# Optimization experiments

Measured on AMD Instinct MI355X. Metric: run time of the kernel, lower is better.

Reference implementation:

```python
import functools
import jax, jax.numpy as jnp
from jax import lax

D_MODEL = 1024
BATCH = 32
SEQ = 256
DEPTH = 1
DEC_BATCH = 8
DEC_SEQ = 1024
PAST_LEN = 256

GRID_W = 64
N_HEADS = 8
N_KV_HEADS = 2
HEAD_DIM = 64
GROUP = N_HEADS // N_KV_HEADS
ATTN_W = N_HEADS * HEAD_DIM
KV_W = N_KV_HEADS * HEAD_DIM
WINDOW = 128
ATTN_SCALE = HEAD_DIM ** -0.5
ROPE_BASE = 10000.0
ROPE_PAIRS_AXIS = HEAD_DIM // 4
D_RNN = 512
N_RNN_BLOCKS = 8
RNN_BLOCK = D_RNN // N_RNN_BLOCKS
CONV_W = 4
CONV_LEFT = 2
RG_C = 8.0
D_MIX = ATTN_W + D_RNN
D_IN = ATTN_W + 2 * KV_W + 2 * D_RNN
N_MOD = 6
PEER_HEADS = 8
N_KEYS = 128
N_EXPERTS = N_KEYS * N_KEYS
PEER_DQ = 256
PEER_TOPK = 16
PEER_BLOCK = 128
EPS = 1e-6


def rms_norm(x, g):
    xf = x.astype(jnp.float32)
    y = xf * lax.rsqrt(jnp.mean(xf * xf, axis=-1, keepdims=True) + EPS)
    return (y * g.astype(jnp.float32)).astype(x.dtype)


def modulated_norm(x, g, shift, scale):
    return rms_norm(x, g) * (1 + scale) + shift


def adaln_mods(cvec, w_mod, b_mod):
    m = jnp.einsum('...d,de->...e', jax.nn.silu(cvec), w_mod) + b_mod
    return jnp.split(m, N_MOD, axis=-1)


def centred_dwconv(x, conv_w, conv_b):
    S = x.shape[1]
    xp = jnp.pad(x, ((0, 0), (CONV_LEFT, CONV_W - 1 - CONV_LEFT), (0, 0)))
    y = conv_b
    for j in range(CONV_W):
        y = y + xp[:, j:j + S] * conv_w[j]
    return y


def mixer_inputs(h, w_in, conv_w, conv_b):
    B, S = h.shape[:2]
    p = jnp.einsum('bsd,dp->bsp', h, w_in)
    q, k, v, xr, yg = jnp.split(p, [ATTN_W, ATTN_W + KV_W, ATTN_W + 2 * KV_W, ATTN_W + 2 * KV_W + D_RNN], axis=-1)
    q = q.reshape(B, S, N_HEADS, HEAD_DIM)
    k = k.reshape(B, S, N_KV_HEADS, HEAD_DIM)
    v = v.reshape(B, S, N_KV_HEADS, HEAD_DIM)
    xr = centred_dwconv(xr, conv_w, conv_b)
    return q, k, v, xr, yg


def block_diag(x, w):
    xb = x.reshape(x.shape[:-1] + (N_RNN_BLOCKS, RNN_BLOCK))
    return jnp.einsum('bsnc,ncd->bsnd', xb, w).reshape(x.shape)


def _lin_combine(left, right):
    a1, b1 = left
    a2, b2 = right
    return (a1 * a2, a2 * b1 + b2)


def rglru_direction(xr, w_a, b_a, w_i, b_i, lam, h0, reverse):
    xf = xr.astype(jnp.float32)
    r = jax.nn.sigmoid(block_diag(xf, w_a) + b_a)
    gi = jax.nn.sigmoid(block_diag(xf, w_i) + b_i)
    log_a = -RG_C * r * jax.nn.softplus(-lam.astype(jnp.float32))
    a = jnp.exp(log_a)
    b = jnp.sqrt(-jnp.expm1(2.0 * log_a)) * gi * xf
    a_cum, b_cum = lax.associative_scan(_lin_combine, (a, b), reverse=reverse, axis=1)
    return a_cum * h0[:, None, :].astype(jnp.float32) + b_cum


def rglru_mixer(xr, yg, rg_w_a, rg_b_a, rg_w_i, rg_b_i, rg_lambda, h0_f, h0_b):
    hf = rglru_direction(xr, rg_w_a[0], rg_b_a[0], rg_w_i[0], rg_b_i[0], rg_lambda[0], h0_f, False)
    hb = rglru_direction(xr, rg_w_a[1], rg_b_a[1], rg_w_i[1], rg_b_i[1], rg_lambda[1], h0_b, True)
    o = ((hf + hb) * jax.nn.gelu(yg.astype(jnp.float32))).astype(xr.dtype)
    return o, hf[:, -1], hb[:, 0]


def axial_rope(rows):
    row = jnp.repeat(jnp.arange(rows, dtype=jnp.float32), GRID_W)
    col = jnp.tile(jnp.arange(GRID_W, dtype=jnp.float32), rows)
    inv = ROPE_BASE ** (-jnp.arange(ROPE_PAIRS_AXIS, dtype=jnp.float32) / ROPE_PAIRS_AXIS)
    ang = jnp.concatenate([row[:, None] * inv, col[:, None] * inv], axis=-1)
    return jnp.cos(ang), jnp.sin(ang)


def apply_rope(x, cos, sin):
    xf = x.astype(jnp.float32)
    c = cos[None, :, None, :]
    s = sin[None, :, None, :]
    x1, x2 = xf[..., :HEAD_DIM // 2], xf[..., HEAD_DIM // 2:]
    return jnp.concatenate([x1 * c - x2 * s, x2 * c + x1 * s], axis=-1).astype(x.dtype)


def context_attention(q, k, v, sink):
    B, S = q.shape[:2]
    qg = q.reshape(B, S, N_KV_HEADS, GROUP, HEAD_DIM)
    s = jnp.einsum('bqkgd,bckd->bkgqc', qg, k).astype(jnp.float32) * ATTN_SCALE
    sk = jnp.broadcast_to(sink.astype(jnp.float32).reshape(1, N_KV_HEADS, GROUP, 1, 1), s.shape[:-1] + (1,))
    p = jax.nn.softmax(jnp.concatenate([s, sk], axis=-1), axis=-1)[..., :-1]
    o = jnp.einsum('bkgqc,bckd->bqkgd', p.astype(v.dtype), v)
    return o.reshape(B, S, ATTN_W)


def band_blocks(t, nb):
    B = t.shape[0]
    tp = jnp.pad(t, ((0, 0), (WINDOW, WINDOW), (0, 0), (0, 0))).reshape(B, nb + 2, WINDOW, N_KV_HEADS, HEAD_DIM)
    return jnp.concatenate([tp[:, :-2], tp[:, 1:-1], tp[:, 2:]], axis=2)


def latent_attention(q, k, v, sink, *, cos, sin, k_ctx, v_ctx):
    B, S = q.shape[:2]
    nb = S // WINDOW
    q = apply_rope(q, cos, sin)
    k = apply_rope(k, cos, sin)
    qb = q.reshape(B, nb, WINDOW, N_KV_HEADS, GROUP, HEAD_DIM)
    k_band = band_blocks(k, nb)
    v_band = band_blocks(v, nb)
    s_band = jnp.einsum('bnqkgd,bnckd->bkgnqc', qb, k_band).astype(jnp.float32) * ATTN_SCALE
    s_ctx = jnp.einsum('bnqkgd,bckd->bkgnqc', qb, k_ctx).astype(jnp.float32) * ATTN_SCALE
    blk = jnp.arange(nb)[:, None, None]
    qpos = blk * WINDOW + jnp.arange(WINDOW)[None, :, None]
    kpos = (blk - 1) * WINDOW + jnp.arange(3 * WINDOW)[None, None, :]
    mask = (jnp.abs(qpos - kpos) <= WINDOW) & (kpos >= 0) & (kpos < S)
    s_band = jnp.where(mask, s_band, -jnp.inf)
    sk = jnp.broadcast_to(sink.astype(jnp.float32).reshape(1, N_KV_HEADS, GROUP, 1, 1, 1), s_ctx.shape[:-1] + (1,))
    p = jax.nn.softmax(jnp.concatenate([s_band, s_ctx, sk], axis=-1), axis=-1)
    n_band = 3 * WINDOW
    n_ctx = k_ctx.shape[1]
    p_band = p[..., :n_band].astype(v.dtype)
    p_ctx = p[..., n_band:n_band + n_ctx].astype(v.dtype)
    o = (jnp.einsum('bkgnqc,bnckd->bnqkgd', p_band, v_band)
         + jnp.einsum('bkgnqc,bckd->bnqkgd', p_ctx, v_ctx))
    return o.reshape(B, S, ATTN_W)


def peer(h, w_query, sub_keys, u_tab, v_tab):
    B, S, D = h.shape
    xt = h.reshape((B * S) // PEER_BLOCK, PEER_BLOCK, D)

    def retrieve(xb):
        q = jnp.einsum('td,dhq->thq', xb, w_query)
        q1, q2 = jnp.split(q, 2, axis=-1)
        s1 = jnp.einsum('thq,hkq->thk', q1, sub_keys[:, 0]).astype(jnp.float32)
        s2 = jnp.einsum('thq,hkq->thk', q2, sub_keys[:, 1]).astype(jnp.float32)
        v1, i1 = lax.top_k(s1, PEER_TOPK)
        v2, i2 = lax.top_k(s2, PEER_TOPK)
        cand = (v1[..., :, None] + v2[..., None, :]).reshape(PEER_BLOCK, PEER_HEADS, PEER_TOPK * PEER_TOPK)
        cid = (i1[..., :, None] * N_KEYS + i2[..., None, :]).reshape(PEER_BLOCK, PEER_HEADS, PEER_TOPK * PEER_TOPK)
        best, pos = lax.top_k(cand, PEER_TOPK)
        eid = jnp.take_along_axis(cid, pos, axis=-1)
        g = jax.nn.softmax(best, axis=-1)
        u = jnp.take(u_tab, eid, axis=0)
        act = jax.nn.gelu(jnp.einsum('td,thkd->thk', xb, u).astype(jnp.float32))
        vv = jnp.take(v_tab, eid, axis=0)
        return jnp.einsum('thk,thkd->td', (g * act).astype(vv.dtype), vv)

    return lax.map(retrieve, xt).reshape(B, S, D)


def trunk_layer(x, mods, lw, attend, h0_f, h0_b):
    (g_mix, g_ffn, w_in, conv_w, conv_b, rg_w_a, rg_b_a, rg_w_i, rg_b_i, rg_lambda,
     attn_sink, w_out, pq, psk, pu, pv) = lw
    sh1, sc1, ga1, sh2, sc2, ga2 = mods
    h = modulated_norm(x, g_mix, sh1, sc1)
    q, k, v, xr, yg = mixer_inputs(h, w_in, conv_w, conv_b)
    o_att = attend(q, k, v, attn_sink)
    o_rnn, hf, hb = rglru_mixer(xr, yg, rg_w_a, rg_b_a, rg_w_i, rg_b_i, rg_lambda, h0_f, h0_b)
    mix = jnp.concatenate([o_att, o_rnn.astype(o_att.dtype)], axis=-1)
    x = x + ga1 * jnp.einsum('bsm,md->bsd', mix, w_out)
    h2 = modulated_norm(x, g_ffn, sh2, sc2)
    x = x + ga2 * peer(h2, pq, psk, pu, pv)
    return x, k, v, hf, hb


def setup_inputs(seed: int = 0) -> dict:
    key = jax.random.key(seed)
    ks = jax.random.split(key, 32)
    f32 = jnp.float32
    nrm = lambda k, shape, s: jax.random.normal(k, shape, f32) * s
    a0 = jax.random.uniform(ks[13], (DEPTH, 2, D_RNN), f32, 0.9, 0.999)
    sig = a0 ** (1.0 / RG_C)
    rg_lambda = jnp.log(sig) - jnp.log1p(-sig)
    return {
        "x_prompt": nrm(ks[0], (BATCH, SEQ, D_MODEL), 1.0),
        "x_sample": nrm(ks[1], (DEC_BATCH, DEC_SEQ, D_MODEL), 1.0),
        "cache_k": nrm(ks[2], (DEC_BATCH, DEPTH, PAST_LEN, N_KV_HEADS, HEAD_DIM), 1.0),
        "cache_v": nrm(ks[3], (DEC_BATCH, DEPTH, PAST_LEN, N_KV_HEADS, HEAD_DIM), 1.0),
        "state_rnn": nrm(ks[4], (DEC_BATCH, DEPTH, 2, D_RNN), 0.5),
        "c": nrm(ks[5], (DEC_BATCH, D_MODEL), 1.0),
        "c_ctx": nrm(ks[6], (D_MODEL,), 1.0),
        "w_mod": nrm(ks[7], (DEPTH, D_MODEL, N_MOD * D_MODEL), 0.5 * D_MODEL ** -0.5),
        "b_mod": nrm(ks[8], (DEPTH, N_MOD * D_MODEL), 0.02),
        "g_norm_mix": 1.0 + nrm(ks[9], (DEPTH, D_MODEL), 0.1),
        "g_norm_ffn": 1.0 + nrm(ks[10], (DEPTH, D_MODEL), 0.1),
        "w_in": nrm(ks[11], (DEPTH, D_MODEL, D_IN), D_MODEL ** -0.5),
        "conv_w": nrm(ks[12], (DEPTH, CONV_W, D_RNN), CONV_W ** -0.5),
        "conv_b": nrm(ks[14], (DEPTH, D_RNN), 0.02),
        "rg_w_a": nrm(ks[15], (DEPTH, 2, N_RNN_BLOCKS, RNN_BLOCK, RNN_BLOCK), RNN_BLOCK ** -0.5),
        "rg_b_a": nrm(ks[16], (DEPTH, 2, D_RNN), 0.02),
        "rg_w_i": nrm(ks[17], (DEPTH, 2, N_RNN_BLOCKS, RNN_BLOCK, RNN_BLOCK), RNN_BLOCK ** -0.5),
        "rg_b_i": nrm(ks[18], (DEPTH, 2, D_RNN), 0.02),
        "rg_lambda": rg_lambda,
        "attn_sink": nrm(ks[19], (DEPTH, N_HEADS), 0.5),
        "w_out": nrm(ks[20], (DEPTH, D_MIX, D_MODEL), D_MIX ** -0.5),
        "peer_w_query": nrm(ks[21], (DEPTH, D_MODEL, PEER_HEADS, PEER_DQ), D_MODEL ** -0.5),
        "peer_sub_keys": nrm(ks[22], (DEPTH, PEER_HEADS, 2, N_KEYS, PEER_DQ // 2), (PEER_DQ // 2) ** -0.5),
        "peer_u": nrm(ks[23], (DEPTH, N_EXPERTS, D_MODEL), D_MODEL ** -0.5),
        "peer_v": nrm(ks[24], (DEPTH, N_EXPERTS, D_MODEL), PEER_HEADS ** -0.5),
        "g_final": 1.0 + nrm(ks[25], (D_MODEL,), 0.1),
    }


def reference(x_prompt, x_sample, cache_k, cache_v, state_rnn, c, c_ctx, w_mod, b_mod,
              g_norm_mix, g_norm_ffn, w_in, conv_w, conv_b, rg_w_a, rg_b_a, rg_w_i, rg_b_i,
              rg_lambda, attn_sink, w_out, peer_w_query, peer_sub_keys, peer_u, peer_v, g_final):
    n_lat = x_sample.shape[1]
# ... rest of the reference not shown
```

## Files before the change

kernel.hip:

```cpp
#include <hip/hip_runtime.h>
#include <cstdio>
#include <cstdint>

#ifndef MK_DUP
#define MK_DUP -1
#endif
#ifndef MK_DRY_SKIP
#define MK_DRY_SKIP 0
#endif
#ifndef MK_N_LAUNCHES
#define MK_N_LAUNCHES 1
#endif

namespace pg8 {
#define PG8_LAS __attribute__((address_space(3)))
typedef unsigned short bf16_t;
typedef short bf16x8 __attribute__((ext_vector_type(8)));
typedef float f32x4 __attribute__((ext_vector_type(4)));
typedef unsigned u32x4 __attribute__((ext_vector_type(4)));
typedef unsigned u32x2 __attribute__((ext_vector_type(2)));
constexpr int BM = 256, BK = 64, HALF = 128, HTB = HALF * BK * 2, STAGE_BYTES = 8 * HTB, NXCD = 8, WGM = 8;

__host__ __device__ __forceinline__ int lds_byte(int r, int c) { const int st = (r >> 4) * 2 + (c >> 5), rr = r & 15, cc = c & 31, ob = rr * 64 + cc * 2; return st * 1024 + (ob ^ (((ob >> 9) & 1) << 5)); }
__host__ __device__ __forceinline__ void stage_rc(int b, int& R, int& C) { const int st = b / 1024, sb = b % 1024, swz = sb ^ (((sb >> 9) & 1) << 5); R = (st >> 1) * 16 + swz / 64; C = (st & 1) * 32 + (swz % 64) / 2; }
// ... 327 lines not shown
            for (int j = 0; j < NMODV; ++j) { const float s = ldsf[j * DM + k]; acc[j][0] += s * w[0]; acc[j][1] += s * w[1]; acc[j][2] += s * w[2]; acc[j][3] += s * w[3]; } }
#pragma unroll
        for (int j = 0; j < NMODV; ++j)
#pragma unroll
            for (int i = 0; i < 4; ++i) { float a = acc[j][i]; a += __shfl_xor(a, 8); a += __shfl_xor(a, 16); a += __shfl_xor(a, 32); acc[j][i] = a; }
        float* red = ldsf + NMODV * DM;
        if (lane < 8) {
#pragma unroll
            for (int j = 0; j < NMODV; ++j)
#pragma unroll
                for (int i = 0; i < 4; ++i) red[(wave * NMODV + j) * 32 + 4 * c4 + i] = acc[j][i];
        }
        __syncthreads();
        if (tid < NMODV * 32) { const int j = tid >> 5, col = tid & 31; float s = F.in[I_BMOD][e0 + col];
#pragma unroll
            for (int w = 0; w < 8; ++w) s += red[(w * NMODV + j) * 32 + col];
            ((float*)(F.ws + WS_MODS))[j * MODW + e0 + col] = s; }
        __syncthreads();
    }
    if (v < 256) {
        const int hh = v >> 4, dt = v & 15, d0 = 64 * dt;
        float* At = ldsf;
        float* Bkt = ldsf + 128 * 64;
        const float* wq = F.in[I_PWQ] + hh * 128;
        const float* sk = F.in[I_PSK] + (size_t)hh * 128 * 128;
#pragma unroll
        for (int i = 0; i < 4; ++i) { const int f = tid + 512 * i, d = f & 63, q4 = f >> 6; const f32x4 a = *(const f32x4*)(wq + (size_t)(d0 + d) * 2048 + 4 * q4);
            At[(4 * q4 + 0) * 64 + d] = a[0]; At[(4 * q4 + 1) * 64 + d] = a[1]; At[(4 * q4 + 2) * 64 + d] = a[2]; At[(4 * q4 + 3) * 64 + d] = a[3]; }
#pragma unroll
        for (int i = 0; i < 8; ++i) { const int f = tid + 512 * i, key = f & 127, q4 = f >> 7; const f32x4 b = *(const f32x4*)(sk + (size_t)key * 128 + 4 * q4);
            Bkt[(4 * q4 + 0) * 128 + key] = b[0]; Bkt[(4 * q4 + 1) * 128 + key] = b[1]; Bkt[(4 * q4 + 2) * 128 + key] = b[2]; Bkt[(4 * q4 + 3) * 128 + key] = b[3]; }
        __syncthreads();
        const int dg = tid & 15, kg = tid >> 4;
        float acc[4][4];
#pragma unroll
        for (int i = 0; i < 4; ++i)
#pragma unroll
            for (int j = 0; j < 4; ++j) acc[i][j] = 0.f;
#pragma unroll 4
        for (int q = 0; q < 128; ++q) { const f32x4 a = *(const f32x4*)(At + q * 64 + 4 * dg); const f32x4 b = *(const f32x4*)(Bkt + q * 128 + 4 * kg);
#pragma unroll
            for (int i = 0; i < 4; ++i)
#pragma unroll
                for (int j = 0; j < 4; ++j) acc[i][j] += a[i] * b[j]; }
        bf16* WcT = (bf16*)(F.ws + WS_WC);
#pragma unroll
        for (int j = 0; j < 4; ++j) { v2u o; o.x = pk2(acc[0][j], acc[1][j]); o.y = pk2(acc[2][j], acc[3][j]);
            *(v2u*)(WcT + (size_t)(hh * 128 + 4 * kg + j) * DM + d0 + 4 * dg) = o; }
        __syncthreads();
    }
    const int gw = v * NWAVES + wave, NGW = F.G * NWAVES;
    float* scr = ldsf + wave * 4096;
    {
        constexpr int I_IN = (DM / 64) * (D_IN / 32), I_OUT = (DM / 64) * (DM / 32), I_RG = 32 * 2;
        constexpr int NIT = I_IN + I_OUT + I_RG;
        for (int it = gw; it < NIT; it += NGW) {
            int r = it;
            if (r < I_IN) { p0_transpose_item(F.in[I_WIN], DM, D_IN, (bf16*)(F.ws + WS_WIN), scr, r, lane, MapWin()); continue; } r -= I_IN;
            if (r < I_OUT) { p0_transpose_item(F.in[I_WOUT], DM, DM, (bf16*)(F.ws + WS_WOUT), scr, r, lane, MapId()); continue; } r -= I_OUT;
            { const int mm = r >> 1, sub = r & 1, dir = mm >> 4, n = (mm >> 1) & 7, gate = mm & 1;
              const float* src = (gate ? F.in[I_RGWI] : F.in[I_RGWA]) + (size_t)(dir * 8 + n) * 4096;
              bf16* dst = (bf16*)(F.ws + WS_RGW) + (size_t)((dir * 8 + n) * 2 + gate) * 4096;
              p0_transpose_item(src, 64, 64, dst, scr, sub, lane, MapId(), -LOG2E); }
        }
    }
    for (int it0 = 4 * gw; it0 < 2 * 16384; it0 += 4 * NGW) {
        f32x4 a[4][4];
#pragma unroll
        for (int r = 0; r < 4; ++r) { const int it = it0 + r, tb = it >> 14, row = it & 16383;
            const float* src = (tb ? F.in[I_PV] : F.in[I_PU]) + (size_t)row * DM + 16 * lane;
#pragma unroll
            for (int j = 0; j < 4; ++j) a[r][j] = *(const f32x4*)(src + 4 * j); }
        float am[4];
#pragma unroll
        for (int r = 0; r < 4; ++r) { float m = 0.f;
#pragma unroll
            for (int j = 0; j < 4; ++j) m = fmaxf(m, fmaxf(fmaxf(fabsf(a[r][j][0]), fabsf(a[r][j][1])), fmaxf(fabsf(a[r][j][2]), fabsf(a[r][j][3]))));
            am[r] = m; }
#pragma unroll
        for (int r = 0; r < 4; ++r) am[r] = wave_max(am[r]);
#pragma unroll
        for (int r = 0; r < 4; ++r) { const int it = it0 + r, tb = it >> 14, row = it & 16383;
            if (tb) {
                const float inv = am[r] > 0.f ? 127.f / am[r] : 0.f;
                v4u o4;
#pragma unroll
                for (int j = 0; j < 4; ++j) { unsigned w = 0;
#pragma unroll
                    for (int i = 0; i < 4; ++i) { int q = (int)rintf(a[r][j][i] * inv); q = q > 127 ? 127 : (q < -127 ? -127 : q); w |= ((unsigned)q & 0xffu) << (8 * i); }
                    o4[j] = w; }
                *(v4u*)(F.ws + WS_V + (size_t)row * DM + 16 * lane) = o4;
                if (lane == 0) ((float*)(F.ws + WS_SV))[row] = am[r] * (1.f / 127.f);
            } else {
                const float inv = am[r] > 0.f ? 7.f / am[r] : 0.f;
                v2u o2;
#pragma unroll
                for (int h = 0; h < 2; ++h) { unsigned w = 0;
#pragma unroll
                    for (int c = 0; c < 8; ++c) { int q = (int)rintf(a[r][2 * h + (c >> 2)][c & 3] * inv); q = q > 7 ? 7 : (q < -7 ? -7 : q); w |= ((unsigned)q & 0xfu) << (4 * c); }
                    o2[h] = w; }
                *(v2u*)(F.ws + WS_U + (size_t)row * (DM / 2) + 8 * lane) = o2;
                if (lane == 0) ((float*)(F.ws + WS_SU))[row] = am[r] * (1.f / 7.f);
            } }
    }
    const int gt = v * 512 + tid, NGT = F.G * 512;
    for (int e = gt; e < 8 * 256 * 128; e += NGT) {
        const int c = e & 127, bp = e >> 7, kvh = c >> 6, p = c & 63, old = (p & 1) ? 32 + (p >> 1) : (p >> 1);
        ((bf16*)(F.ws + WS_CK))[e] = (bf16)f2bf(F.in[I_CK][(size_t)bp * 128 + kvh * 64 + old]);
    }
    for (int e = gt; e < 8 * 256 * 128; e += NGT) {
        const int pos = e & 255, d = (e >> 8) & 63, kvh = (e >> 14) & 1, b = e >> 15;
        ((bf16*)(F.ws + WS_CVT))[e] = (bf16)f2bf(F.in[I_CV][(size_t)(b * 256 + pos) * 128 + kvh * 64 + d]);
    }
    for (int e = gt; e < 1024 * 32; e += NGT) {
        const int s = e >> 5, i = e & 31, row = s >> 6, col = s & 63;
        const float inv = powf(10000.0f, -(float)(i & 15) / 16.0f);
        const float ang = (i < 16 ? (float)row : (float)col) * inv;
        f32x2 cs; cs.x = cosf(ang); cs.y = sinf(ang);
        ((f32x2*)(F.ws + WS_ROPE))[e] = cs;
    }
}

__device__ __forceinline__ void bias_items(Frame& F) {
    const int gw = F.vcu * NWAVES + F.wave, NGW = F.G * NWAVES, lane = F.lane;
    const float* mods = (const float*)(F.ws + WS_MODS); const bf16* WcT = (const bf16*)(F.ws + WS_WC); float* BIAS = (float*)(F.ws + WS_BIAS);
    for (int n = gw; n < 2048; n += NGW) {
        const v4u a = *(const v4u*)(WcT + (size_t)n * DM + 16 * lane), b = *(const v4u*)(WcT + (size_t)n * DM + 16 * lane + 8);
        float w[16];
        w[0] = bflo(a.x); w[1] = bfhi(a.x); w[2] = bflo(a.y); w[3] = bfhi(a.y); w[4] = bflo(a.z); w[5] = bfhi(a.z); w[6] = bflo(a.w); w[7] = bfhi(a.w);
        w[8] = bflo(b.x); w[9] = bfhi(b.x); w[10] = bflo(b.y); w[11] = bfhi(b.y); w[12] = bflo(b.z); w[13] = bfhi(b.z); w[14] = bflo(b.w); w[15] = bfhi(b.w);
#pragma unroll 1
        for (int j = 0; j < NMODV; ++j) { const float* sh = mods + (size_t)j * MODW + 3 * DM + 16 * lane; float d = 0.f;
#pragma unroll
            for (int q = 0; q < 4; ++q) { const f32x4 v = *(const f32x4*)(sh + 4 * q); d += v[0] * w[4 * q] + v[1] * w[4 * q + 1] + v[2] * w[4 * q + 2] + v[3] * w[4 * q + 3]; }
            d = wave_sum(d); if (lane == 0) BIAS[j * 2048 + n] = d; }
    }
}
__device__ __forceinline__ void norm_phase(Frame& F, int which) {
    const int gw = F.vcu * NWAVES + F.wave, NGW = F.G * NWAVES, lane = F.lane;
    const float* mods = (const float*)(F.ws + WS_MODS);
    const float* g = F.in[which ? I_GFFN : I_GMIX];
    bf16* H = (bf16*)(F.ws + WS_H);
    for (int tok = gw; tok < NTOK; tok += NGW) {
        const float* xr = which ? F.out + O_Y + (size_t)tok * DM : x_row(F, tok);
        const float* mv = mods + (size_t)mod_index(tok) * MODW + (which ? 3 * DM : 0);
        f32x4 v[4]; float ss = 0.f;
#pragma unroll
        for (int j = 0; j < 4; ++j) { v[j] = *(const f32x4*)(xr + 256 * j + 4 * lane); ss += (v[j][0] * v[j][0] + v[j][1] * v[j][1]) + (v[j][2] * v[j][2] + v[j][3] * v[j][3]); }
        const float rstd = 1.f / sqrtf(wave_sum(ss) * (1.f / DM) + EPS);
#pragma unroll
        for (int j = 0; j < 4; ++j) { const int e = 256 * j + 4 * lane;
            const f32x4 gg = *(const f32x4*)(g + e), sh = *(const f32x4*)(mv + e), sc = *(const f32x4*)(mv + DM + e);
            f32x4 o;
#pragma unroll
            for (int i = 0; i < 4; ++i) o[i] = v[j][i] * rstd * gg[i] * (1.f + sc[i]) + sh[i];
            v2u w; w.x = pk2(o[0], o[1]); w.y = pk2(o[2], o[3]); *(v2u*)(H + (size_t)tok * DM + e) = w; }
    }
}

struct EpiInProj {
    static constexpr bool PERM = true;
    bf16 *q, *k, *vT, *xr, *yg; float *newk, *newv; const f32x4* rope4;
    __device__ __forceinline__ void operator()(const f32x4 (&acc)[2][2][4][2], const pg8::Unit& u, int wr, int wc, int fr, int fq) const {
        const bool lat = u.pm >= 32;
        const int pn = u.pn;
#pragma unroll
        for (int ai = 0; ai < 2; ++ai)
#pragma unroll
            for (int m = 0; m < 4; ++m) {
                const int row = u.pm * 256 + ai * 128 + wr * 64 + m * 16 + fr;
                const int pos = lat ? ((row - NCTX) & 1023) : (row & 255);
#pragma unroll
                for (int bj = 0; bj < 2; ++bj) {
                    const int c = pn * 256 + bj * 128 + wc * 32 + 8 * fq;
                    f32x4 v0 = acc[ai][bj][m][0], v1 = acc[ai][bj][m][1];
// ... 449 lines not shown
                 : "=&v"(r[0]), "=&v"(r[1]), "=&v"(r[2]), "=&v"(r[3]) : "v"(voff), "s"(b0), "s"(b1), "s"(b2), "s"(b3) : "memory");
}
#define P7_VMWAIT(N, R) asm volatile("s_waitcnt vmcnt(" #N ")" : "+v"(R[0]), "+v"(R[1]), "+v"(R[2]), "+v"(R[3]) :: "memory")
__device__ __forceinline__ int mbcnt64(unsigned long long m) { return (int)__builtin_amdgcn_mbcnt_hi((unsigned)(m >> 32), __builtin_amdgcn_mbcnt_lo((unsigned)m, 0u)); }
__device__ __forceinline__ int rfl(int v) { return __builtin_amdgcn_readfirstlane(v); }
__device__ __forceinline__ float rflf(float v) { return __builtin_bit_cast(float, __builtin_amdgcn_readfirstlane(__builtin_bit_cast(int, v))); }

__device__ __forceinline__ void p7_phase(Frame& F, bool dry) {
    const int lane0 = F.lane, wave = F.wave;
    if (dry && (MK_DRY_SKIP & 16) && wave >= 4) return;
    unsigned char* wl = F.lds + wave * P7_WL;
    unsigned* TL = (unsigned*)(wl + P7_TL); int* TE = (int*)(wl + P7_TE); float* TG = (float*)(wl + P7_TG);
    float* LG = (float*)(wl + P7_LG); float* LSU = (float*)(wl + P7_LSU); unsigned char* H2Q = wl + P7_H2Q; float* HST = (float*)(wl + P7_HST);
    const bf16* SC = (const bf16*)(F.ws + WS_SC); const bf16* H2 = (const bf16*)(F.ws + WS_H);
    const unsigned char* U8 = F.ws + WS_U; const unsigned char* V8 = F.ws + WS_V;
    const float* SU = (const float*)(F.ws + WS_SU); const float* SV = (const float*)(F.ws + WS_SV);
    const float* mods = (const float*)(F.ws + WS_MODS); const float* SSP = (const float*)(F.ws + WS_SSP);
    unsigned ctabp = 0;
#pragma unroll
    for (int s = 0; s < 4; ++s) { const int c = 16 * s + (lane0 & 15); int i, j;
        if (c < 16) { i = 0; j = c; } else if (c < 24) { i = 1; j = c - 16; } else if (c < 29) { i = 2; j = c - 24; } else if (c < 33) { i = 3; j = c - 29; } else if (c < 36) { i = 4; j = c - 33; }
        else if (c < 38) { i = 5; j = c - 36; } else if (c < 40) { i = 6; j = c - 38; } else if (c < 42) { i = 7; j = c - 40; } else if (c < 50) { i = c - 34; j = 0; } else { i = -1; j = 0; }
        ctabp |= (unsigned)(i < 0 ? 255 : i * 16 + j) << (8 * s); }
    const int ntg = NTOK / (F.G * NWAVES * 4);
#pragma unroll 1
    for (int tg = 0; tg < ntg; ++tg) {
        const int tok0 = (F.vcu * ntg + tg) * (NWAVES * 4) + wave * 4;
        int lane = F.lane; asm volatile("" : "+v"(lane));
        {
            v4u craw[4], nraw[4]; v4u ch0, ch1, nh0, nh1;
#define P7_TLOAD(R, H0, H1, tk) do { const bf16* sp_ = SC + (size_t)(tk) * 2048 + (lane >> 4) * 128 + (lane & 15) * 8; \
                _Pragma("unroll") for (int ps = 0; ps < 4; ++ps) R[ps] = *(const v4u*)(sp_ + ps * 512); \
                H0 = *(const v4u*)(H2 + (size_t)(tk) * DM + 16 * lane); H1 = *(const v4u*)(H2 + (size_t)(tk) * DM + 16 * lane + 8); } while (0)
            P7_TLOAD(craw, ch0, ch1, tok0);
#pragma unroll 1
            for (int s = 0; s < 4; ++s) {
                if (s < 3) P7_TLOAD(nraw, nh0, nh1, tok0 + s + 1);
                const int tokc = tok0 + s;
                const f32x4* spp = (const f32x4*)(SSP + (size_t)tokc * 16); const f32x4 q0 = spp[0], q1 = spp[1], q2 = spp[2], q3 = spp[3];
                const float* shp = mods + (size_t)mod_index(tokc) * MODW + 3 * DM + 16 * lane;
                const f32x4 sh0 = *(const f32x4*)(shp), sh1 = *(const f32x4*)(shp + 4), sh2v = *(const f32x4*)(shp + 8), sh3 = *(const f32x4*)(shp + 12);
                unsigned ctab_ = ctabp; asm volatile("" : "+v"(ctab_));
                topk_token(craw, TL, lane, ctab_, TE + s * 128, TG + s * 128);
                const v4u a = ch0, b = ch1;
                const float ssr = ((q0[0] + q0[1]) + (q0[2] + q0[3])) + ((q1[0] + q1[1]) + (q1[2] + q1[3])) + ((q2[0] + q2[1]) + (q2[2] + q2[3])) + ((q3[0] + q3[1]) + (q3[2] + q3[3]));
                const float rstd = 1.f / sqrtf(ssr * (1.f / DM) + EPS);
                float hv[16];
                hv[0] = bflo(a.x); hv[1] = bfhi(a.x); hv[2] = bflo(a.y); hv[3] = bfhi(a.y); hv[4] = bflo(a.z); hv[5] = bfhi(a.z); hv[6] = bflo(a.w); hv[7] = bfhi(a.w);
                hv[8] = bflo(b.x); hv[9] = bfhi(b.x); hv[10] = bflo(b.y); hv[11] = bfhi(b.y); hv[12] = bflo(b.z); hv[13] = bfhi(b.z); hv[14] = bflo(b.w); hv[15] = bfhi(b.w);
#pragma unroll
                for (int i = 0; i < 4; ++i) { hv[i] = hv[i] * rstd + sh0[i]; hv[4 + i] = hv[4 + i] * rstd + sh1[i]; hv[8 + i] = hv[8 + i] * rstd + sh2v[i]; hv[12 + i] = hv[12 + i] * rstd + sh3[i]; }
                float am = 0.f;
#pragma unroll
                for (int i = 0; i < 16; ++i) am = fmaxf(am, fabsf(hv[i]));
                am = wave_max(am);
                const float inv = am > 0.f ? 119.f / am : 0.f;
                if (lane == 0) HST[s] = am * (1.f / 119.f);
                v4u qv;
#pragma unroll
                for (int j = 0; j < 4; ++j) { unsigned w = 0;
#pragma unroll
                    for (int i = 0; i < 4; ++i) { int q = (int)rintf(hv[4 * j + i] * inv); w |= ((unsigned)q & 0xffu) << (8 * i); }
                    qv[j] = w; }
                *(v4u*)(H2Q + s * 1024 + 16 * lane) = qv;
#pragma unroll
                for (int ps = 0; ps < 4; ++ps) craw[ps] = nraw[ps];
                ch0 = nh0; ch1 = nh1;
            }
#undef P7_TLOAD
        }
        {
            unsigned* LEO = (unsigned*)(wl + P7_LE);
            int ee0[4], ee1[4]; float gg0[4], gg1[4], us0[4], us1[4], vs0[4], vs1[4];
#pragma unroll
            for (int s = 0; s < 4; ++s) { ee0[s] = TE[s * 128 + lane]; ee1[s] = TE[s * 128 + 64 + lane]; gg0[s] = TG[s * 128 + lane]; gg1[s] = TG[s * 128 + 64 + lane]; }
#pragma unroll
            for (int s = 0; s < 4; ++s) { us0[s] = SU[ee0[s]]; us1[s] = SU[ee1[s]]; vs0[s] = SV[ee0[s]]; vs1[s] = SV[ee1[s]]; }
#pragma unroll
            for (int s = 0; s < 4; ++s) { const int e0 = ee0[s], e1 = ee1[s]; const int c0 = e0 >> P7_CSH, c1 = e1 >> P7_CSH; int base = s * 128;
#pragma unroll
                for (int c = 0; c < P7_NCH; ++c) {
                    const unsigned long long m0 = __ballot(c0 == c), m1 = __ballot(c1 == c);
                    const int n0 = __popcll(m0), n = n0 + __popcll(m1);
                    if (c0 == c) { const int p = base + mbcnt64(m0); LEO[p] = (unsigned)e0 << 10; LG[p] = gg0[s] * vs0[s]; LSU[p] = us0[s]; }
                    if (c1 == c) { const int p = base + n0 + mbcnt64(m1); LEO[p] = (unsigned)e1 << 10; LG[p] = gg1[s] * vs1[s]; LSU[p] = us1[s]; }
                    base += n;
                } }
        }
        typedef __attribute__((address_space(1))) v4u GV4;
#define P7_SLOAD(R, t, BASE) do { const v4u eo_ = *(const v4u*)(LEOs + 4 * (t)); \
            _Pragma("unroll") for (int r = 0; r < 4; ++r) { unsigned o_ = eo_[r] + j16; asm volatile("" : "+v"(o_)); \
                _Pragma("unroll") for (int i = 0; i < 4; ++i) R[r][i] = *(const GV4*)(BASE + o_ + 256 * i); } \
            __builtin_amdgcn_sched_barrier(0); } while (0)
        if (!(dry && (MK_DRY_SKIP & 1))) {
            int lane_u = F.lane; asm volatile("" : "+v"(lane_u));
            const int su = lane_u >> 4, ju = lane_u & 15; const unsigned j16 = 16u * (unsigned)ju;
            const unsigned* LEOs = (const unsigned*)(wl + P7_LE) + su * 128; float* LGs = LG + su * 128; const float* LSUs = LSU + su * 128;
            const unsigned long long u8i = (unsigned long long)U8;
            unsigned hh[2][4], hl[2][4];
#pragma unroll
            for (int i = 0; i < 2; ++i) { const v4u ha = *(const v4u*)(H2Q + su * 1024 + 512 * i + 32 * ju), hb = *(const v4u*)(H2Q + su * 1024 + 512 * i + 32 * ju + 16);
#pragma unroll
                for (int w = 0; w < 4; ++w) { unsigned lo16[2], hi16[2];
#pragma unroll
                    for (int h = 0; h < 2; ++h) { const unsigned d = (w < 2 ? ha : hb)[2 * (w & 1) + h];
                        const unsigned t = ((d & 0x7f7f7f7fu) + 0x08080808u) ^ (d & 0x80808080u);
                        unsigned l = (t & 0x0f0f0f0fu) ^ 0x08080808u, g = (t >> 4) & 0x0f0f0f0fu;
                        l = (l | (l >> 4)) & 0x00ff00ffu; l = (l | (l >> 8)) & 0xffffu; g = (g | (g >> 4)) & 0x00ff00ffu; g = (g | (g >> 8)) & 0xffffu;
                        lo16[h] = l; hi16[h] = g; }
                    hl[i][w] = lo16[0] | (lo16[1] << 16); hh[i][w] = hi16[0] | (hi16[1] << 16); } }
            const float hs = HST[su];
            const bool b0 = (ju & 1) != 0, b1 = (ju & 2) != 0; const int rr = ju & 3;
            v4u A[4][2], B[4][2], C[4][2], D[4][2];
#define P7_ULOAD(R, t) do { const v4u eo_ = *(const v4u*)(LEOs + 4 * (t)); \
            _Pragma("unroll") for (int r = 0; r < 4; ++r) { unsigned o_ = (eo_[r] >> 1) + j16; asm volatile("" : "+v"(o_)); \
                R[r][0] = *(const GV4*)(u8i + o_); R[r][1] = *(const GV4*)(u8i + o_ + 256); } \
            __builtin_amdgcn_sched_barrier(0); } while (0)
#define P7_SCOMP_U(R, t) do { const float su_ = LSUs[4 * (t) + rr], g_ = LGs[4 * (t) + rr]; int p_[4]; \
                _Pragma("unroll") for (int r = 0; r < 4; ++r) { int ah = 0, al = 0; \
                    _Pragma("unroll") for (int i = 0; i < 2; ++i) { _Pragma("unroll") for (int w = 0; w < 4; ++w) { \
                        ah = __builtin_amdgcn_sdot8((int)hh[i][w], (int)R[r][i][w], ah, false); al = __builtin_amdgcn_sdot8((int)hl[i][w], (int)R[r][i][w], al, false); } } \
                    p_[r] = 16 * ah + al; } \
                const int q01 = (b0 ? p_[1] : p_[0]) + (int)dppu<0xB1>((unsigned)(b0 ? p_[0] : p_[1])); const int q23 = (b0 ? p_[3] : p_[2]) + (int)dppu<0xB1>((unsigned)(b0 ? p_[2] : p_[3])); \
                int q_ = (b1 ? q23 : q01) + (int)dppu<0x4E>((unsigned)(b1 ? q01 : q23)); q_ += (int)dppu<0x128>((unsigned)q_); q_ += (int)dppu<0x124>((unsigned)q_); \
                const float dotf = (float)q_ * (hs * su_); LGs[4 * (t) + rr] = g_ * gelu_fast(dotf); } while (0)
            P7_ULOAD(A, 0); P7_ULOAD(B, 1); P7_ULOAD(C, 2);
#pragma unroll 1
            for (int t = 0; t < 28; t += 4) {
                P7_ULOAD(D, t + 3); P7_SCOMP_U(A, t);
                P7_ULOAD(A, t + 4); P7_SCOMP_U(B, t + 1);
                P7_ULOAD(B, t + 5); P7_SCOMP_U(C, t + 2);
                P7_ULOAD(C, t + 6); P7_SCOMP_U(D, t + 3);
                asm volatile("" ::: "memory");
            }
            P7_ULOAD(D, 31); P7_SCOMP_U(A, 28); P7_SCOMP_U(B, 29); P7_SCOMP_U(C, 30); P7_SCOMP_U(D, 31);
#undef P7_SCOMP_U
#undef P7_ULOAD
        }
        float cscale;
        {
            int lane_q = F.lane; asm volatile("" : "+v"(lane_q));
            const int sq = lane_q >> 4, jq = lane_q & 15;
            const float* lg = LG + sq * 128 + 8 * jq; const f32x4 c0 = *(const f32x4*)lg, c1 = *(const f32x4*)(lg + 4);
            float m = fmaxf(fmaxf(fmaxf(fabsf(c0[0]), fabsf(c0[1])), fmaxf(fabsf(c0[2]), fabsf(c0[3]))), fmaxf(fmaxf(fabsf(c1[0]), fabsf(c1[1])), fmaxf(fabsf(c1[2]), fabsf(c1[3]))));
            m = rowmax16f(m);
            cscale = m * (1.f / 127.f); const float iv = m > 0.f ? 127.f / m : 0.f;
            v2u w; w.x = 0u; w.y = 0u;
#pragma unroll
            for (int k = 0; k < 4; ++k) { w.x |= ((unsigned)(int)rintf(c0[k] * iv) & 0xffu) << (8 * k); w.y |= ((unsigned)(int)rintf(c1[k] * iv) & 0xffu) << (8 * k); }
            *(v2u*)(wl + P7_LQ + (sq * 32 + 2 * jq) * 4) = w;
        }
        int acc[64];
#pragma unroll
        for (int i = 0; i < 64; ++i) acc[i] = 0;
        if (!(dry && (MK_DRY_SKIP & 2))) {
            int lane_v = F.lane; asm volatile("" : "+v"(lane_v));
            const int sv_ = lane_v >> 4, jv = lane_v & 15; const unsigned j16 = 16u * (unsigned)jv;
            const unsigned* LEOs = (const unsigned*)(wl + P7_LE) + sv_ * 128; const int* LQs = (const int*)(wl + P7_LQ) + sv_ * 32;
            const unsigned long long v8i = (unsigned long long)V8;
            v4u A[4][4], B[4][4];
#define P7_SCOMP_V(R, t) do { const int cq_ = LQs[(t)]; \
                _Pragma("unroll") for (int i = 0; i < 4; ++i) { _Pragma("unroll") for (int w = 0; w < 4; ++w) { \
                    const unsigned x_ = __builtin_amdgcn_perm(R[1][i][w], R[0][i][w], 0x05010400u), y_ = __builtin_amdgcn_perm(R[1][i][w], R[0][i][w], 0x07030602u); \
                    const unsigned c_ = __builtin_amdgcn_perm(R[3][i][w], R[2][i][w], 0x05010400u), e_ = __builtin_amdgcn_perm(R[3][i][w], R[2][i][w], 0x07030602u); \
                    const int k0 = (int)__builtin_amdgcn_perm(c_, x_, 0x05040100u), k1 = (int)__builtin_amdgcn_perm(c_, x_, 0x07060302u), k2 = (int)__builtin_amdgcn_perm(e_, y_, 0x05040100u), k3 = (int)__builtin_amdgcn_perm(e_, y_, 0x07060302u); \
                    acc[16 * i + 4 * w + 0] = __builtin_amdgcn_sdot4(k0, cq_, acc[16 * i + 4 * w + 0], false); acc[16 * i + 4 * w + 1] = __builtin_amdgcn_sdot4(k1, cq_, acc[16 * i + 4 * w + 1], false); \
                    acc[16 * i + 4 * w + 2] = __builtin_amdgcn_sdot4(k2, cq_, acc[16 * i + 4 * w + 2], false); acc[16 * i + 4 * w + 3] = __builtin_amdgcn_sdot4(k3, cq_, acc[16 * i + 4 * w + 3], false); } } } while (0)
            P7_SLOAD(A, 0, v8i);
#pragma unroll 1
            for (int t = 0; t < 32; t += 2) {
                P7_SLOAD(B, t + 1, v8i);
                P7_SCOMP_V(A, t);
                P7_SLOAD(A, (t + 2) & 31, v8i);
                P7_SCOMP_V(B, t + 1);
                asm volatile("" ::: "memory");
            }
#undef P7_SCOMP_V
        }
#undef P7_SLOAD
        {
            int lane_f = F.lane; asm volatile("" : "+v"(lane_f));
            const int sf = lane_f >> 4, jf = lane_f & 15; const int tok = tok0 + sf;
            const float* xrow = F.out + O_Y + (size_t)tok * DM + 16 * jf;
            const float* ga2 = mods + (size_t)mod_index(tok0) * MODW + 5 * DM + 16 * jf;
            const float* gf = F.in[I_GFINAL] + 16 * jf;
            float* yrow = dry ? (float*)(F.ws + WS_MIX) + (size_t)(tok & 8191) * DM + 16 * jf : F.out + O_Y + (size_t)tok * DM + 16 * jf;
            float xs[64]; float ss = 0.f;
#pragma unroll
            for (int i = 0; i < 4; ++i) { f32x4 xv[4], gv[4];
#pragma unroll
                for (int w = 0; w < 4; ++w) { xv[w] = *(const f32x4*)(xrow + 256 * i + 4 * w); gv[w] = *(const f32x4*)(ga2 + 256 * i + 4 * w); }
#pragma unroll
                for (int w = 0; w < 4; ++w)
#pragma unroll
                    for (int k = 0; k < 4; ++k) { const float t = xv[w][k] + gv[w][k] * ((float)acc[16 * i + 4 * w + k] * cscale); xs[16 * i + 4 * w + k] = t; ss += t * t; } }
            const float rstd = 1.f / sqrtf(rowsum16f(ss) * (1.f / DM) + EPS);
#pragma unroll
            for (int i = 0; i < 4; ++i) { f32x4 gfv[4];
#pragma unroll
                for (int w = 0; w < 4; ++w) gfv[w] = *(const f32x4*)(gf + 256 * i + 4 * w);
#pragma unroll
                for (int w = 0; w < 4; ++w) { f32x4 o;
#pragma unroll
                    for (int k = 0; k < 4; ++k) o[k] = xs[16 * i + 4 * w + k] * rstd * gfv[w][k];
                    *(f32x4*)(yrow + 256 * i + 4 * w) = o; } }
        }
    }
}

__global__ void __launch_bounds__(NWAVES * 64, 2) mk_fwd(Args args) {
    extern __shared__ __attribute__((aligned(16))) unsigned char lds[];
    Frame F;
    F.lds = lds;
    F.tid = threadIdx.x; F.lane = F.tid & 63; F.wave = __builtin_amdgcn_readfirstlane(F.tid >> 6);
    F.G = gridDim.x; { const int bx = blockIdx.x; F.vcu = (F.G % 8 == 0) ? (bx % 8) * (F.G / 8) + bx / 8 : bx; }
    F.in = args.in; F.out = args.out; F.ws = args.ws;
    LAS unsigned char* lds3 = (LAS unsigned char*)lds;
    volatile LAS unsigned* MISC = (volatile LAS unsigned*)(lds3 + MISC_OFF);
    for (int u = F.tid; u < (LDS_BYTES - LDSCTL_OFF) / 4; u += NWAVES * 64) ((LAS unsigned*)(lds3 + LDSCTL_OFF))[u] = 0u;
    __syncthreads();
    unsigned* ctl = (unsigned*)(args.ws + WS_CTL);
    XcdBarrier bar; bar.bar = ctl + CW_BAR; bar.x = 0; bar.st = nullptr;
    const bool one_launch = (args.ph_hi - args.ph_lo) > 1;
    if (one_launch) bar = xcd_barrier_post(ctl + CW_BAR, MISC + 8);
    const int lo = args.ph_lo, hi = args.ph_hi;
#ifndef MK_PHASE_MASK
#define MK_PHASE_MASK 0xff
#endif
#define IN(k) (((MK_PHASE_MASK >> (k)) & 1) && lo <= (k) && (k) < hi)
#define SEAM(k) do { if (IN(k) && IN((k) + 1)) xcd_barrier(bar); } while (0)

#define DUPQ(k) (MK_DUP == (k))
    if (IN(0)) { if (DUPQ(0)) { p0_phase(F); xcd_barrier(bar); } p0_phase(F); SEAM(0); }
    if (IN(1)) { if (DUPQ(1)) { norm_phase(F, 0); xcd_barrier(bar); } norm_phase(F, 0); bias_items(F); SEAM(1); }
    if (IN(2)) {
        pg8::Gemm g{(const pg8::bf16_t*)(F.ws + WS_H), (const pg8::bf16_t*)(F.ws + WS_WIN), NTOK, D_IN, DM}; pg8::StaticOrder S; S.init(NTOK, D_IN, F.G, (int)blockIdx.x);
        EpiInProj E{(bf16*)(F.ws + WS_Q), (bf16*)(F.ws + WS_K), (bf16*)(F.ws + WS_VT), (bf16*)(F.ws + WS_XR), (bf16*)(F.ws + WS_YG), F.out + O_NEWK, F.out + O_NEWV, (const f32x4*)(F.ws + WS_ROPE)};
        if (DUPQ(2)) { pg8::gemm_phase<EpiInProj, pg8::StaticOrder, true, true>(lds3, g, S, E); xcd_barrier(bar); }
        pg8::gemm_phase<EpiInProj, pg8::StaticOrder, true, true>(lds3, g, S, E);
        SEAM(2);
    }
    if (IN(3)) { if (DUPQ(3)) { p3_phase(F, MK_P3_TYPES); xcd_barrier(bar); } p3_phase(F); SEAM(3); }
    if (IN(4)) {
        pg8::Gemm g{(const pg8::bf16_t*)(F.ws + WS_MIX), (const pg8::bf16_t*)(F.ws + WS_WOUT), NTOK, DM, DM}; pg8::StaticOrder S; S.init(NTOK, DM, F.G, (int)blockIdx.x);
        EpiOutProj E{F.in[I_XP], F.in[I_XS], (const float*)(F.ws + WS_MODS), F.in[I_GFFN], F.out + O_Y, (bf16*)(F.ws + WS_H), (float*)(F.ws + WS_SSP)};
        if (DUPQ(4)) { pg8::gemm_phase<EpiOutProj, pg8::StaticOrder, true, true>(lds3, g, S, E); xcd_barrier(bar); }
        pg8::gemm_phase<EpiOutProj, pg8::StaticOrder, true, true>(lds3, g, S, E);
        SEAM(4);
    }
    if (IN(6)) {
        pg8::Gemm g{(const pg8::bf16_t*)(F.ws + WS_H), (const pg8::bf16_t*)(F.ws + WS_WC), NTOK, 2048, DM}; pg8::StaticOrder S; S.init(NTOK, 2048, F.G, (int)blockIdx.x);
        EpiScores E{(bf16*)(F.ws + WS_SC), (const float*)(F.ws + WS_SSP), (const float*)(F.ws + WS_BIAS)};
        if (DUPQ(6)) { pg8::gemm_phase<EpiScores, pg8::StaticOrder, true, true>(lds3, g, S, E); xcd_barrier(bar); }
        pg8::gemm_phase<EpiScores, pg8::StaticOrder, true, true>(lds3, g, S, E);
        SEAM(6);
    }
    if (IN(7)) { if (DUPQ(7)) { p7_phase(F, true); xcd_barrier(bar); } p7_phase(F, false); }
#undef IN
#undef SEAM
}

extern "C" void kernel_launch(void* const* d_in, const int* in_sizes, int n_in, void* d_out, int out_size, void* d_ws, size_t ws_size, hipStream_t stream) {
    static int grid = 0;
    if (grid == 0) {
        if (n_in != 26 || ws_size < WS_END) { fprintf(stderr, "kernel_launch: unexpected n_in %d / ws %zu\n", n_in, ws_size); grid = -1; return; }
        int dev = 0, cus = 0, per_cu = 0;
        if (hipGetDevice(&dev) != hipSuccess || hipDeviceGetAttribute(&cus, hipDeviceAttributeMultiprocessorCount, dev) != hipSuccess) { grid = -1; return; }
        if (hipFuncSetAttribute((const void*)mk_fwd, hipFuncAttributeMaxDynamicSharedMemorySize, LDS_BYTES) != hipSuccess) { fprintf(stderr, "kernel_launch: hipFuncSetAttribute failed\n"); grid = -1; return; }
        if (hipOccupancyMaxActiveBlocksPerMultiprocessor(&per_cu, (const void*)mk_fwd, NWAVES * 64, LDS_BYTES) != hipSuccess || per_cu < 1)
            fprintf(stderr, "kernel_launch: occupancy query reports %d blocks per CU\n", per_cu);
        (void)hipGetLastError();
        grid = cus;
        if (grid != 256) fprintf(stderr, "kernel_launch: note: %d CUs\n", grid);
    }
    if (grid < 0) return;
    (void)hipMemsetAsync((char*)d_ws + WS_CTL, 0, CTL_ZERO_BYTES, stream);
    Args a{};
    for (int i = 0; i < 26; ++i) a.in[i] = (const float*)d_in[i];
    a.out = (float*)d_out; a.ws = (unsigned char*)d_ws;
    if (MK_N_LAUNCHES == 1) {
        a.ph_lo = 0; a.ph_hi = N_PHASES; a.li = 0;
        hipLaunchKernelGGL(mk_fwd, dim3(grid), dim3(NWAVES * 64), LDS_BYTES, stream, a);
    } else {
        for (int li = 0; li < N_PHASES; ++li) { a.ph_lo = li; a.ph_hi = li + 1; a.li = li;
            hipLaunchKernelGGL(mk_fwd, dim3(grid), dim3(NWAVES * 64), LDS_BYTES, stream, a); }
    }
}
```

Measured before the change: 685.3 us.

## Quantize PEER value experts to int4 and deepen the gather pipeline

The PEER value table (peer_v) is now stored as offset-biased int4 with a per-row scale of max/7 instead of int8, which halves the bytes gathered per retrieved expert. The value accumulation unpacks nibbles with masks and shifts, feeds them to sdot4, and removes the +8 bias afterwards by subtracting 8 times the summed quantized query. The gather loop becomes triple-buffered with three register sets and half-width loads, and the epilogue indexing is remapped to the new per-lane column layout. The cost is much coarser quantization of the value weights, which increases numerical error.

```diff
diff --git a/kernel.hip b/kernel.hip
--- a/kernel.hip
+++ b/kernel.hip
@@ -433,15 +433,15 @@
 #pragma unroll
         for (int r = 0; r < 4; ++r) { const int it = it0 + r, tb = it >> 14, row = it & 16383;
             if (tb) {
-                const float inv = am[r] > 0.f ? 127.f / am[r] : 0.f;
-                v4u o4;
-#pragma unroll
-                for (int j = 0; j < 4; ++j) { unsigned w = 0;
-#pragma unroll
-                    for (int i = 0; i < 4; ++i) { int q = (int)rintf(a[r][j][i] * inv); q = q > 127 ? 127 : (q < -127 ? -127 : q); w |= ((unsigned)q & 0xffu) << (8 * i); }
-                    o4[j] = w; }
-                *(v4u*)(F.ws + WS_V + (size_t)row * DM + 16 * lane) = o4;
-                if (lane == 0) ((float*)(F.ws + WS_SV))[row] = am[r] * (1.f / 127.f);
+                const float inv = am[r] > 0.f ? 7.f / am[r] : 0.f;
+                v2u o2;
+#pragma unroll
+                for (int h = 0; h < 2; ++h) { unsigned w = 0;
+#pragma unroll
+                    for (int c = 0; c < 8; ++c) { int q = (int)rintf(a[r][2 * h + (c >> 2)][c & 3] * inv); q = q > 7 ? 7 : (q < -7 ? -7 : q); w |= ((unsigned)(q + 8) & 0xfu) << (4 * c); }
+                    o2[h] = w; }
+                *(v2u*)(F.ws + WS_V + (size_t)row * (DM / 2) + 8 * lane) = o2;
+                if (lane == 0) ((float*)(F.ws + WS_SV))[row] = am[r] * (1.f / 7.f);
             } else {
                 const float inv = am[r] > 0.f ? 7.f / am[r] : 0.f;
                 v2u o2;
@@ -1057,16 +1057,12 @@
                 for (int c = 0; c < P7_NCH; ++c) {
                     const unsigned long long m0 = __ballot(c0 == c), m1 = __ballot(c1 == c);
                     const int n0 = __popcll(m0), n = n0 + __popcll(m1);
-                    if (c0 == c) { const int p = base + mbcnt64(m0); LEO[p] = (unsigned)e0 << 10; LG[p] = gg0[s] * vs0[s]; LSU[p] = us0[s]; }
-                    if (c1 == c) { const int p = base + n0 + mbcnt64(m1); LEO[p] = (unsigned)e1 << 10; LG[p] = gg1[s] * vs1[s]; LSU[p] = us1[s]; }
+                    if (c0 == c) { const int p = base + mbcnt64(m0); LEO[p] = (unsigned)e0 << 9; LG[p] = gg0[s] * vs0[s]; LSU[p] = us0[s]; }
+                    if (c1 == c) { const int p = base + n0 + mbcnt64(m1); LEO[p] = (unsigned)e1 << 9; LG[p] = gg1[s] * vs1[s]; LSU[p] = us1[s]; }
                     base += n;
                 } }
         }
         typedef __attribute__((address_space(1))) v4u GV4;
-#define P7_SLOAD(R, t, BASE) do { const v4u eo_ = *(const v4u*)(LEOs + 4 * (t)); \
-            _Pragma("unroll") for (int r = 0; r < 4; ++r) { unsigned o_ = eo_[r] + j16; asm volatile("" : "+v"(o_)); \
-                _Pragma("unroll") for (int i = 0; i < 4; ++i) R[r][i] = *(const GV4*)(BASE + o_ + 256 * i); } \
-            __builtin_amdgcn_sched_barrier(0); } while (0)
         if (!(dry && (MK_DRY_SKIP & 1))) {
             int lane_u = F.lane; asm volatile("" : "+v"(lane_u));
             const int su = lane_u >> 4, ju = lane_u & 15; const unsigned j16 = 16u * (unsigned)ju;
@@ -1088,7 +1084,7 @@
             const bool b0 = (ju & 1) != 0, b1 = (ju & 2) != 0; const int rr = ju & 3;
             v4u A[4][2], B[4][2], C[4][2], D[4][2];
 #define P7_ULOAD(R, t) do { const v4u eo_ = *(const v4u*)(LEOs + 4 * (t)); \
-            _Pragma("unroll") for (int r = 0; r < 4; ++r) { unsigned o_ = (eo_[r] >> 1) + j16; asm volatile("" : "+v"(o_)); \
+            _Pragma("unroll") for (int r = 0; r < 4; ++r) { unsigned o_ = eo_[r] + j16; asm volatile("" : "+v"(o_)); \
                 R[r][0] = *(const GV4*)(u8i + o_); R[r][1] = *(const GV4*)(u8i + o_ + 256); } \
             __builtin_amdgcn_sched_barrier(0); } while (0)
 #define P7_SCOMP_U(R, t) do { const float su_ = LSUs[4 * (t) + rr], g_ = LGs[4 * (t) + rr]; int p_[4]; \
@@ -1112,7 +1108,7 @@
 #undef P7_SCOMP_U
 #undef P7_ULOAD
         }
-        float cscale;
+        float cscale; int sumq8;
         {
             int lane_q = F.lane; asm volatile("" : "+v"(lane_q));
             const int sq = lane_q >> 4, jq = lane_q & 15;
@@ -1124,6 +1120,10 @@
 #pragma unroll
             for (int k = 0; k < 4; ++k) { w.x |= ((unsigned)(int)rintf(c0[k] * iv) & 0xffu) << (8 * k); w.y |= ((unsigned)(int)rintf(c1[k] * iv) & 0xffu) << (8 * k); }
             *(v2u*)(wl + P7_LQ + (sq * 32 + 2 * jq) * 4) = w;
+            int sq8 = 0;
+#pragma unroll
+            for (int k = 0; k < 4; ++k) sq8 += (int)rintf(c0[k] * iv) + (int)rintf(c1[k] * iv);
+            sumq8 = 8 * rowsum16i(sq8);
         }
         int acc[64];
 #pragma unroll
@@ -1133,52 +1133,63 @@
             const int sv_ = lane_v >> 4, jv = lane_v & 15; const unsigned j16 = 16u * (unsigned)jv;
             const unsigned* LEOs = (const unsigned*)(wl + P7_LE) + sv_ * 128; const int* LQs = (const int*)(wl + P7_LQ) + sv_ * 32;
             const unsigned long long v8i = (unsigned long long)V8;
-            v4u A[4][4], B[4][4];
+            v4u A[4][2], B[4][2], C[4][2];
+#define P7_VLOAD(R, t) do { const v4u eo_ = *(const v4u*)(LEOs + 4 * (t)); \
+            _Pragma("unroll") for (int r = 0; r < 4; ++r) { unsigned o_ = eo_[r] + j16; asm volatile("" : "+v"(o_)); \
+                R[r][0] = *(const GV4*)(v8i + o_); R[r][1] = *(const GV4*)(v8i + o_ + 256); } \
+            __builtin_amdgcn_sched_barrier(0); } while (0)
 #define P7_SCOMP_V(R, t) do { const int cq_ = LQs[(t)]; \
-                _Pragma("unroll") for (int i = 0; i < 4; ++i) { _Pragma("unroll") for (int w = 0; w < 4; ++w) { \
+                _Pragma("unroll") for (int i = 0; i < 2; ++i) { _Pragma("unroll") for (int w = 0; w < 4; ++w) { \
                     const unsigned x_ = __builtin_amdgcn_perm(R[1][i][w], R[0][i][w], 0x05010400u), y_ = __builtin_amdgcn_perm(R[1][i][w], R[0][i][w], 0x07030602u); \
                     const unsigned c_ = __builtin_amdgcn_perm(R[3][i][w], R[2][i][w], 0x05010400u), e_ = __builtin_amdgcn_perm(R[3][i][w], R[2][i][w], 0x07030602u); \
-                    const int k0 = (int)__builtin_amdgcn_perm(c_, x_, 0x05040100u), k1 = (int)__builtin_amdgcn_perm(c_, x_, 0x07060302u), k2 = (int)__builtin_amdgcn_perm(e_, y_, 0x05040100u), k3 = (int)__builtin_amdgcn_perm(e_, y_, 0x07060302u); \
-                    acc[16 * i + 4 * w + 0] = __builtin_amdgcn_sdot4(k0, cq_, acc[16 * i + 4 * w + 0], false); acc[16 * i + 4 * w + 1] = __builtin_amdgcn_sdot4(k1, cq_, acc[16 * i + 4 * w + 1], false); \
-                    acc[16 * i + 4 * w + 2] = __builtin_amdgcn_sdot4(k2, cq_, acc[16 * i + 4 * w + 2], false); acc[16 * i + 4 * w + 3] = __builtin_amdgcn_sdot4(k3, cq_, acc[16 * i + 4 * w + 3], false); } } } while (0)
-            P7_SLOAD(A, 0, v8i);
+                    unsigned tb_[4]; tb_[0] = __builtin_amdgcn_perm(c_, x_, 0x05040100u); tb_[1] = __builtin_amdgcn_perm(c_, x_, 0x07060302u); tb_[2] = __builtin_amdgcn_perm(e_, y_, 0x05040100u); tb_[3] = __builtin_amdgcn_perm(e_, y_, 0x07060302u); \
+                    _Pragma("unroll") for (int b = 0; b < 4; ++b) { \
+                        acc[32 * i + 8 * w + 2 * b]     = __builtin_amdgcn_sdot4((int)(tb_[b] & 0x0f0f0f0fu), cq_, acc[32 * i + 8 * w + 2 * b], false); \
+                        acc[32 * i + 8 * w + 2 * b + 1] = __builtin_amdgcn_sdot4((int)((tb_[b] >> 4) & 0x0f0f0f0fu), cq_, acc[32 * i + 8 * w + 2 * b + 1], false); } } } } while (0)
+            P7_VLOAD(A, 0); P7_VLOAD(B, 1);
 #pragma unroll 1
-            for (int t = 0; t < 32; t += 2) {
-                P7_SLOAD(B, t + 1, v8i);
-                P7_SCOMP_V(A, t);
-                P7_SLOAD(A, (t + 2) & 31, v8i);
-                P7_SCOMP_V(B, t + 1);
+            for (int t = 0; t < 30; t += 3) {
+                P7_VLOAD(C, t + 2); P7_SCOMP_V(A, t);
+                P7_VLOAD(A, t + 3); P7_SCOMP_V(B, t + 1);
+                P7_VLOAD(B, t + 4); P7_SCOMP_V(C, t + 2);
                 asm volatile("" ::: "memory");
             }
+            P7_SCOMP_V(A, 30); P7_SCOMP_V(B, 31);
 #undef P7_SCOMP_V
-        }
-#undef P7_SLOAD
+#undef P7_VLOAD
+        }
         {
             int lane_f = F.lane; asm volatile("" : "+v"(lane_f));
             const int sf = lane_f >> 4, jf = lane_f & 15; const int tok = tok0 + sf;
-            const float* xrow = F.out + O_Y + (size_t)tok * DM + 16 * jf;
-            const float* ga2 = mods + (size_t)mod_index(tok0) * MODW + 5 * DM + 16 * jf;
-            const float* gf = F.in[I_GFINAL] + 16 * jf;
-            float* yrow = dry ? (float*)(F.ws + WS_MIX) + (size_t)(tok & 8191) * DM + 16 * jf : F.out + O_Y + (size_t)tok * DM + 16 * jf;
+            const float* xrow = F.out + O_Y + (size_t)tok * DM + 32 * jf;
+            const float* ga2 = mods + (size_t)mod_index(tok0) * MODW + 5 * DM + 32 * jf;
+            const float* gf = F.in[I_GFINAL] + 32 * jf;
+            float* yrow = dry ? (float*)(F.ws + WS_MIX) + (size_t)(tok & 8191) * DM + 32 * jf : F.out + O_Y + (size_t)tok * DM + 32 * jf;
             float xs[64]; float ss = 0.f;
 #pragma unroll
-            for (int i = 0; i < 4; ++i) { f32x4 xv[4], gv[4];
-#pragma unroll
-                for (int w = 0; w < 4; ++w) { xv[w] = *(const f32x4*)(xrow + 256 * i + 4 * w); gv[w] = *(const f32x4*)(ga2 + 256 * i + 4 * w); }
-#pragma unroll
-                for (int w = 0; w < 4; ++w)
-#pragma unroll
-                    for (int k = 0; k < 4; ++k) { const float t = xv[w][k] + gv[w][k] * ((float)acc[16 * i + 4 * w + k] * cscale); xs[16 * i + 4 * w + k] = t; ss += t * t; } }
+            for (int i = 0; i < 2; ++i) {
+#pragma unroll
+                for (int hh_ = 0; hh_ < 2; ++hh_) { f32x4 xv[4], gv[4];
+#pragma unroll
+                    for (int q = 0; q < 4; ++q) { xv[q] = *(const f32x4*)(xrow + 512 * i + 16 * hh_ + 4 * q); gv[q] = *(const f32x4*)(ga2 + 512 * i + 16 * hh_ + 4 * q); }
+#pragma unroll
+                    for (int q = 0; q < 4; ++q)
+#pragma unroll
+                        for (int k = 0; k < 4; ++k) { const int ci = 32 * i + 16 * hh_ + 4 * q + k; const float t = xv[q][k] + gv[q][k] * ((float)(acc[ci] - sumq8) * cscale); xs[ci] = t; ss += t * t; }
+                    asm volatile("" ::: "memory"); } }
             const float rstd = 1.f / sqrtf(rowsum16f(ss) * (1.f / DM) + EPS);
 #pragma unroll
-            for (int i = 0; i < 4; ++i) { f32x4 gfv[4];
-#pragma unroll
-                for (int w = 0; w < 4; ++w) gfv[w] = *(const f32x4*)(gf + 256 * i + 4 * w);
-#pragma unroll
-                for (int w = 0; w < 4; ++w) { f32x4 o;
-#pragma unroll
-                    for (int k = 0; k < 4; ++k) o[k] = xs[16 * i + 4 * w + k] * rstd * gfv[w][k];
-                    *(f32x4*)(yrow + 256 * i + 4 * w) = o; } }
+            for (int i = 0; i < 2; ++i) {
+#pragma unroll
+                for (int hh_ = 0; hh_ < 2; ++hh_) { f32x4 gfv[4];
+#pragma unroll
+                    for (int q = 0; q < 4; ++q) gfv[q] = *(const f32x4*)(gf + 512 * i + 16 * hh_ + 4 * q);
+#pragma unroll
+                    for (int q = 0; q < 4; ++q) { f32x4 o;
+#pragma unroll
+                        for (int k = 0; k < 4; ++k) o[k] = xs[32 * i + 16 * hh_ + 4 * q + k] * rstd * gfv[q][k];
+                        *(f32x4*)(yrow + 512 * i + 16 * hh_ + 4 * q) = o; }
+                    asm volatile("" ::: "memory"); } }
         }
     }
 }
```

Result: faster. 635.8 us (-7.2%).
